# Kernel optimization log

Hardware: AMD Instinct MI355X
Metric: run time of the kernel (lower is better)

Reference implementation:

```python
"""One inference step of a hybrid streaming encoder trunk (YOCO-style dual path), DEPTH layers.

Layer pattern (DEPTH=2): layer 0 (mixer A) = RMSNorm + half-step SwiGLU FFN -> RMSNorm + multi-scale
causal pooling mixer -> RMSNorm + half-step SwiGLU FFN. The shared K/V and per-head log-forget values are
projected once from RMSNorm(residual after the last A layer). Layer 1 (mixer B) = half-step FFN ->
forgetting attention (own queries / output projection, shared K/V) -> half-step FFN. Final RMSNorm.

Inputs:
  x_prompt   (BATCH, SEQ, D_MODEL)            first SEQ frames of BATCH new streams (positions 0..SEQ-1)
  x_sample   (DEC_BATCH, DEC_SEQ, D_MODEL)    next frames of DEC_BATCH running streams (positions PAST_LEN..)
  cache_pool (N_A_LAYERS, DEC_BATCH, POOL_HIST, D_MODEL)  last POOL_HIST normalised pooling-mixer inputs
  cache_k    (DEC_BATCH, PAST_LEN, N_HEADS, HEAD_DIM)     shared keys of the PAST_LEN cached frames
  cache_v    (DEC_BATCH, PAST_LEN, N_HEADS, HEAD_DIM)     shared values
  cache_logf (DEC_BATCH, PAST_LEN, N_HEADS)               per-row, per-head log forget values
  followed by the weights.
Outputs (tuple):
  y_prompt     (BATCH, SEQ, D_MODEL)
  y_sample     (DEC_BATCH, DEC_SEQ, D_MODEL)
  pool_prompt  (N_A_LAYERS, BATCH, POOL_HIST, D_MODEL)     pooling state left by the prompt frames
  pool_sample  (N_A_LAYERS, DEC_BATCH, POOL_HIST, D_MODEL) updated pooling state of the sample streams
  k_prompt     (BATCH, SEQ, N_HEADS, HEAD_DIM)     new shared key rows of the prompt frames
  v_prompt     (BATCH, SEQ, N_HEADS, HEAD_DIM)
  logf_prompt  (BATCH, SEQ, N_HEADS)
  k_sample     (DEC_BATCH, DEC_SEQ, N_HEADS, HEAD_DIM) new shared key rows of the sample frames
  v_sample     (DEC_BATCH, DEC_SEQ, N_HEADS, HEAD_DIM)
  logf_sample  (DEC_BATCH, DEC_SEQ, N_HEADS)
"""
import jax, jax.numpy as jnp
from jax import lax

D_MODEL = 1024
BATCH = 2
SEQ = 8192
DEPTH = 2
DEC_BATCH = 8
DEC_SEQ = 64
PAST_LEN = 2048

N_A_LAYERS = DEPTH // 2
N_B_LAYERS = DEPTH - N_A_LAYERS
POOL_WINDOWS = (2, 4, 8, 16)
N_POOL_GROUPS = len(POOL_WINDOWS)
POOL_GROUP = D_MODEL // N_POOL_GROUPS
POOL_HIST = max(POOL_WINDOWS) - 1
N_HEADS = 16
HEAD_DIM = D_MODEL // N_HEADS
HD = N_HEADS * HEAD_DIM
D_FF = ((8 * D_MODEL // 3 + 127) // 128) * 128
Q_BLOCK = 128
RMS_EPS = 1e-6
FORGET_BIAS_INIT = 2.0


def _rms_norm(x, g):
    xf = x.astype(jnp.float32)
    y = xf * lax.rsqrt(jnp.mean(xf * xf, axis=-1, keepdims=True) + RMS_EPS)
    return (y * g.astype(jnp.float32)).astype(x.dtype)


def _swiglu(h, w_in, w_out):
    g, u = jnp.split(h @ w_in, 2, axis=-1)
    return (jax.nn.silu(g) * u) @ w_out


def _pool_mix(hist, u, pos0, w_pool, scale):
    B, T, D = u.shape
    full = jnp.concatenate([hist.astype(jnp.float32), u.astype(jnp.float32)], axis=1)
    cs = jnp.concatenate([jnp.zeros((B, 1, D), jnp.float32), jnp.cumsum(full, axis=1)], axis=1)
    P = POOL_HIST
    end = cs[:, P + 1:P + 1 + T]
    pos = pos0 + jnp.arange(T)
    outs = []
    for g, w in enumerate(POOL_WINDOWS):
        sl = slice(g * POOL_GROUP, (g + 1) * POOL_GROUP)
        start = cs[:, P + 1 - w:P + 1 - w + T, sl]
        cnt = jnp.minimum(pos + 1, w).astype(jnp.float32)[None, :, None]
        mean = (end[..., sl] - start) / cnt
        outs.append(mean - u[..., sl].astype(jnp.float32))
    d = jnp.stack(outs, axis=2).astype(u.dtype)
    y = jnp.einsum('btgc,gcd->btgd', d, w_pool).reshape(B, T, D)
    return y * scale


def _forget_attention(q, k, v, c_q, c_k):
    B, Tq = q.shape[0], q.shape[1]
    Tk = k.shape[1]
    scale = HEAD_DIM ** -0.5
    k_pos = jnp.arange(Tk)
    q_pos = jnp.arange(Tq) + (Tk - Tq)
    c_kT = jnp.transpose(c_k, (0, 2, 1))

    def block(args):
        qb, cqb, posb = args
        s = jnp.einsum('bqhd,bkhd->bhqk', qb, k, preferred_element_type=jnp.float32) * scale
        decay = jnp.transpose(cqb, (0, 2, 1))[..., None] - c_kT[:, :, None, :]
        mask = k_pos[None, :] <= posb[:, None]
        s = jnp.where(mask, s + decay, -jnp.inf)
        p = jax.nn.softmax(s, axis=-1)
        return jnp.einsum('bhqk,bkhd->bqhd', p.astype(v.dtype), v)

    if Tq <= Q_BLOCK:
        return block((q, c_q, q_pos))
    nb = Tq // Q_BLOCK
    qb = q.reshape(B, nb, Q_BLOCK, N_HEADS, HEAD_DIM).transpose(1, 0, 2, 3, 4)
    cqb = c_q.reshape(B, nb, Q_BLOCK, N_HEADS).transpose(1, 0, 2, 3)
    pb = q_pos.reshape(nb, Q_BLOCK)
    o = lax.map(block, (qb, cqb, pb))
    return o.transpose(1, 0, 2, 3, 4).reshape(B, Tq, N_HEADS, HEAD_DIM)


def _trunk(x, pool_hist, past, weights):
    (ln_ffn1, ln_mix, ln_ffn2, w_ffn_in, w_ffn_out, w_pool, pool_scale,
     ln_kv, w_kv, w_fgate, b_fgate, w_q, w_o, ln_final) = weights
    B, T, _ = x.shape
    pos0 = 0 if past is None else past[0].shape[1]
    new_pool = []
    k_all = v_all = c_k = c_q = None
    k_new = v_new = logf_new = None
    for l in range(DEPTH):
        x = x + 0.5 * _swiglu(_rms_norm(x, ln_ffn1[l]), w_ffn_in[l, 0], w_ffn_out[l, 0])
        u = _rms_norm(x, ln_mix[l])
        if l < N_A_LAYERS:
            hist = pool_hist[l].astype(u.dtype)
            x = x + _pool_mix(hist, u, pos0, w_pool[l], pool_scale[l])
            new_pool.append(jnp.concatenate([hist, u], axis=1)[:, -POOL_HIST:])
        else:
            j = l - N_A_LAYERS
            q = (u @ w_q[j]).reshape(B, T, N_HEADS, HEAD_DIM)
            o = _forget_attention(q, k_all, v_all, c_q, c_k)
            x = x + o.reshape(B, T, HD) @ w_o[j]
        x = x + 0.5 * _swiglu(_rms_norm(x, ln_ffn2[l]), w_ffn_in[l, 1], w_ffn_out[l, 1])
        if l == N_A_LAYERS - 1:
            kv_in = _rms_norm(x, ln_kv)
            kv = kv_in @ w_kv
            k_new = kv[..., :HD].reshape(B, T, N_HEADS, HEAD_DIM)
            v_new = kv[..., HD:].reshape(B, T, N_HEADS, HEAD_DIM)
            logf_new = jax.nn.log_sigmoid((kv_in @ w_fgate).astype(jnp.float32) + b_fgate.astype(jnp.float32))
            if past is None:
                k_all, v_all, logf_all = k_new, v_new, logf_new
            else:
                k_all = jnp.concatenate([past[0].astype(k_new.dtype), k_new], axis=1)
                v_all = jnp.concatenate([past[1].astype(v_new.dtype), v_new], axis=1)
                logf_all = jnp.concatenate([past[2].astype(jnp.float32), logf_new], axis=1)
            c_k = jnp.cumsum(logf_all, axis=1)
            c_q = c_k[:, -T:]
    y = _rms_norm(x, ln_final)
    return y, jnp.stack(new_pool), k_new, v_new, logf_new.astype(x.dtype)


def setup_inputs(seed: int = 0) -> dict:
    key = jax.random.key(seed)
    ks = jax.random.split(key, 24)

    def nrm(k, shape, scale):
        return jax.random.normal(k, shape, jnp.float32) * scale

    def gain(k, shape):
        return 1.0 + nrm(k, shape, 0.05)

    return {
        'x_prompt': nrm(ks[0], (BATCH, SEQ, D_MODEL), 1.0),
        'x_sample': nrm(ks[1], (DEC_BATCH, DEC_SEQ, D_MODEL), 1.0),
        'cache_pool': nrm(ks[2], (N_A_LAYERS, DEC_BATCH, POOL_HIST, D_MODEL), 1.0),
        'cache_k': nrm(ks[3], (DEC_BATCH, PAST_LEN, N_HEADS, HEAD_DIM), 1.0),
        'cache_v': nrm(ks[4], (DEC_BATCH, PAST_LEN, N_HEADS, HEAD_DIM), 1.0),
        'cache_logf': jax.nn.log_sigmoid(FORGET_BIAS_INIT + nrm(ks[5], (DEC_BATCH, PAST_LEN, N_HEADS), 1.0)),
        'ln_ffn1': gain(ks[6], (DEPTH, D_MODEL)),
        'ln_mix': gain(ks[7], (DEPTH, D_MODEL)),
        'ln_ffn2': gain(ks[8], (DEPTH, D_MODEL)),
        'w_ffn_in': nrm(ks[9], (DEPTH, 2, D_MODEL, 2 * D_FF), D_MODEL ** -0.5),
        'w_ffn_out': nrm(ks[10], (DEPTH, 2, D_FF, D_MODEL), D_FF ** -0.5),
        'w_pool': nrm(ks[11], (N_A_LAYERS, N_POOL_GROUPS, POOL_GROUP, POOL_GROUP), POOL_GROUP ** -0.5),
        'pool_scale': gain(ks[12], (N_A_LAYERS, D_MODEL)),
        'ln_kv': gain(ks[13], (D_MODEL,)),
        'w_kv': nrm(ks[14], (D_MODEL, 2 * HD), D_MODEL ** -0.5),
        'w_fgate': nrm(ks[15], (D_MODEL, N_HEADS), D_MODEL ** -0.5),
        'b_fgate': FORGET_BIAS_INIT + nrm(ks[16], (N_HEADS,), 0.1),
        'w_q': nrm(ks[17], (N_B_LAYERS, D_MODEL, HD), D_MODEL ** -0.5),
        'w_o': nrm(ks[18], (N_B_LAYERS, HD, D_MODEL), HD ** -0.5),
        'ln_final': gain(ks[19], (D_MODEL,)),
    }


def reference(x_prompt, x_sample, cache_pool, cache_k, cache_v, cache_logf,
              ln_ffn1, ln_mix, ln_ffn2, w_ffn_in, w_ffn_out, w_pool, pool_scale,
              ln_kv, w_kv, w_fgate, b_fgate, w_q, w_o, ln_final):
    weights = (ln_ffn1, ln_mix, ln_ffn2, w_ffn_in, w_ffn_out, w_pool, pool_scale,
               ln_kv, w_kv, w_fgate, b_fgate, w_q, w_o, ln_final)
    prompt_hist = jnp.zeros((N_A_LAYERS, x_prompt.shape[0], POOL_HIST, D_MODEL), x_prompt.dtype)
    y_prompt, pool_prompt, k_prompt, v_prompt, logf_prompt = _trunk(x_prompt, prompt_hist, None, weights)
    y_sample, pool_sample, k_sample, v_sample, logf_sample = _trunk(
        x_sample, cache_pool, (cache_k, cache_v, cache_logf), weights)
    return (y_prompt, y_sample, pool_prompt, pool_sample, k_prompt, v_prompt, logf_prompt,
            k_sample, v_sample, logf_sample)
```

## Files before the change

kernel.hip:

```cpp
#include <hip/hip_runtime.h>
#include <hip/hip_cooperative_groups.h>
#include <cstdio>
#include <cstdint>
#include <cmath>
namespace cg = cooperative_groups;
namespace pg8 {
#define PG8_LAS __attribute__((address_space(3)))
typedef unsigned short bf16_t;
typedef short bf16x8 __attribute__((ext_vector_type(8)));
typedef float f32x4 __attribute__((ext_vector_type(4)));
typedef unsigned u32x4 __attribute__((ext_vector_type(4)));
constexpr int BM = 256, BK = 64, HALF = 128, HTB = HALF * BK * 2  , STAGE_BYTES = 8 * HTB, NXCD = 8, WGM = 8;

__host__ __device__ __forceinline__ int lds_byte(int r, int c) { const int st = (r >> 4) * 2 + (c >> 5), rr = r & 15, cc = c & 31, ob = rr * 64 + cc * 2; return st * 1024 + (ob ^ (((ob >> 9) & 1) << 5)); }
__host__ __device__ __forceinline__ void stage_rc(int b, int& R, int& C) { const int st = b / 1024, sb = b % 1024, swz = sb ^ (((sb >> 9) & 1) << 5); R = (st >> 1) * 16 + swz / 64; C = (st & 1) * 32 + (swz % 64) / 2; }
__host__ __device__ __forceinline__ int perm32(int rho) { const int n = rho >> 4, i = rho & 15; return 8 * (i >> 2) + 4 * n + (i & 3); }

struct Unit { int pm, pn; };
struct Gemm { const bf16_t* A; const bf16_t* Bt; int K; int lda; size_t a_pn_step; };

struct StaticOrder {
    int nM, nN, nwg, G, c;
    __host__ __device__ void init(int M, int N, int G_, int c_) { nM = M / BM; nN = N / BM; nwg = nM * nN; G = G_; c = c_; }
    __host__ __device__ bool next(int i, Unit& u) const {
// ... 526 lines not shown
            { float a = fmaxf(p0[0], p1[0]);
#pragma unroll
              for (int r = 1; r < 16; ++r) a = fmaxf(a, fmaxf(p0[r], p1[r]));
              rm = fmaxf(a, __shfl_xor(a, 32)); }
            if (j == jd) {
                mref = rm;
#pragma unroll
                for (int r = 0; r < 16; ++r) { p0[r] -= rm; p1[r] -= rm; }
            } else if (__any(rm > 0.f)) {
                const float dl = fmaxf(rm, 0.f); mref += dl;
#pragma unroll
                for (int r = 0; r < 16; ++r) { p0[r] -= dl; p1[r] -= dl; }
                const float f = __builtin_amdgcn_exp2f(-dl); l *= f; if (hi == 0) wsf[r32] = f;
                asm volatile("s_waitcnt lgkmcnt(0)" ::: "memory");
#pragma unroll
                for (int d_ = 0; d_ < 2; ++d_)
#pragma unroll
                    for (int r = 0; r < 16; ++r) o[d_][r] *= wsf[crow(r, hi)];
            }
#pragma unroll
            for (int r = 0; r < 16; ++r) { p0[r] = __builtin_amdgcn_exp2f(p0[r]); p1[r] = __builtin_amdgcn_exp2f(p1[r]); }
            { const f32x16 ps = p0 + p1;
              const f32x4 s4 = ((f32x4){ps[0], ps[1], ps[2], ps[3]} + (f32x4){ps[4], ps[5], ps[6], ps[7]}) + ((f32x4){ps[8], ps[9], ps[10], ps[11]} + (f32x4){ps[12], ps[13], ps[14], ps[15]});
              l += (s4[0] + s4[1]) + (s4[2] + s4[3]); }
            u32x4 pw0, pw1, pw2, pw3;
            pw0 = (u32x4){cvtpk_s(p0[0], p0[1]), cvtpk_s(p0[2], p0[3]), cvtpk_s(p0[4], p0[5]), cvtpk_s(p0[6], p0[7])};
            pw1 = (u32x4){cvtpk_s(p0[8], p0[9]), cvtpk_s(p0[10], p0[11]), cvtpk_s(p0[12], p0[13]), cvtpk_s(p0[14], p0[15])};
            pw2 = (u32x4){cvtpk_s(p1[0], p1[1]), cvtpk_s(p1[2], p1[3]), cvtpk_s(p1[4], p1[5]), cvtpk_s(p1[6], p1[7])};
            pw3 = (u32x4){cvtpk_s(p1[8], p1[9]), cvtpk_s(p1[10], p1[11]), cvtpk_s(p1[12], p1[13]), cvtpk_s(p1[14], p1[15])};
            pv(o, vpo + (j & 1) * 8192, __builtin_bit_cast(bf16x8, pw0), __builtin_bit_cast(bf16x8, pw1), __builtin_bit_cast(bf16x8, pw2), __builtin_bit_cast(bf16x8, pw3));
            if (j == 0) done = true;
            else { const float cl = __uint_as_float(__builtin_amdgcn_readlane(__float_as_uint(bpre[3]), 15));
                const float ub = qkb + (cq - cl) - mref; if (!__any(ub > ATT_EXIT_LOG2)) done = true; }
        }
        if (lane == 0) flags[(j & 1) * 8 + wave] = done ? 1u : 0u;
        asm volatile("s_waitcnt lgkmcnt(0)" ::: "memory");
    }
    if (active) {
        l += __shfl_xor(l, 32);
        if (hi == 0) wsf[32 + r32] = l;
        asm volatile("s_waitcnt lgkmcnt(0)" ::: "memory");
        float rli[16];
#pragma unroll
        for (int r = 0; r < 16; ++r) rli[r] = 1.0f / wsf[32 + crow(r, hi)];
#pragma unroll
        for (int r = 0; r < 16; ++r) { const int orow = crow(r, hi);
#pragma unroll
            for (int d0 = 0; d0 < 2; ++d0) { const unsigned w = cvtpk_s(o[d0][r] * rli[r], 0.f); stg[orow * 64 + d0 * 32 + r32] = (bf16)(w & 0xffffu); } }
        asm volatile("s_waitcnt lgkmcnt(0)" ::: "memory");
        bf16* Op = Ob + (size_t)(32 * wave) * 1024;
#pragma unroll
        for (int i = 0; i < 4; ++i) { const int row = i * 8 + (lane >> 3), ch = lane & 7; const u32x4 v = *(const ALAS u32x4*)(stg + row * 64 + ch * 8); *(u32x4*)(Op + (size_t)row * 1024 + ch * 8) = v; }
        asm volatile("s_waitcnt lgkmcnt(0)" ::: "memory");
    }
#undef WG_DMA
}
#undef ATT_LOADK
#undef ATT_LOADV
}

constexpr int NWAVES = 8;
constexpr int DM = 1024, FF = 2816, NH = 16;
constexpr int MP = 16384, MS = 512, M = MP + MS;
constexpr int TP = 8192, TS = 64, PAST = 2048, TKS = PAST + TS;
constexpr float C2 = 0.125f * 1.4426950408889634f;
constexpr float LOG2E = 1.4426950408889634f;
#ifndef MK_N_LAUNCHES
#define MK_N_LAUNCHES 1
#endif
constexpr int NPHASE = 15;
#ifndef PROBE_P0_REPS
#define PROBE_P0_REPS 1
#endif
#ifndef PROBE_P3_REPS
#define PROBE_P3_REPS 1
#endif
#ifndef PROBE_P1_REPS
#define PROBE_P1_REPS 1
#endif
#ifndef PROBE_P2_REPS
#define PROBE_P2_REPS 1
#endif
#ifndef PROBE_P9_REPS
#define PROBE_P9_REPS 1
#endif
#ifndef PROBE_P7_REPS
#define PROBE_P7_REPS 1
#endif
#ifndef USE_XCD_BAR
#define USE_XCD_BAR 1
#endif
#ifndef RUNTIME_DELAY
#define RUNTIME_DELAY 0
#endif
#ifndef RUNTIME_USE_CG
#define RUNTIME_USE_CG 0
#endif
#ifndef PROBE_ATT_REPS
#define PROBE_ATT_REPS 1
#endif
constexpr size_t OFF_Y = 0, OFF_POOLP = 17301504, OFF_POOLS = 17332224, OFF_LFP = 51009536, OFF_LFS = 52320256, OUT_TOTAL = 52328448;
constexpr size_t MiB = 1u << 20;
constexpr size_t WS_BAR = 65536, WS_CNT = 131072;
constexpr size_t WS_KMX = 0, WS_SS = 1 * MiB, WS_CKLP = 3 * MiB, WS_CKLS = 4 * MiB, WS_WFG = 6 * MiB, WS_WPOOL = 7 * MiB;
constexpr size_t WS_WKVIN = 8 * MiB  , WS_WIN00 = 23 * MiB, WS_WIN01 = 34 * MiB, WS_WIN11 = 45 * MiB, WS_WOUT = 56 * MiB  ;
constexpr size_t WOUT_BYTES = (size_t)DM * FF * 2;
constexpr size_t WS_WQ = 78 * MiB, WS_WO = 80 * MiB, WS_XB = 82 * MiB, WS_ACT = 115 * MiB, WS_QO = WS_ACT, WS_DP = WS_ACT + 33 * MiB;
constexpr size_t WS_KB = 206 * MiB, WS_VB = 238 * MiB, WS_KS = 270 * MiB, WS_VS = 303 * MiB, WS_END = 336 * MiB;
static_assert(WS_WOUT + 4 * WOUT_BYTES <= WS_WQ && WS_XB + (size_t)M * DM * 2 <= WS_ACT && WS_ACT + (size_t)M * FF * 2 <= WS_KB && WS_DP + (size_t)M * DM * 2 <= WS_KB, "ws map");
static_assert(WS_KS + (size_t)8 * TKS * DM * 2 <= WS_VS && WS_VS + (size_t)8 * TKS * DM * 2 <= WS_END && WS_CKLS + (size_t)8 * 16 * TKS * 4 <= WS_WFG, "ws map 2");
constexpr int RING_BYTES = 131072, LDS_BYTES = 147456;

#define LAS __attribute__((address_space(3)))
typedef unsigned short bf16;
typedef unsigned v4u __attribute__((ext_vector_type(4)));
typedef unsigned v2u __attribute__((ext_vector_type(2)));
typedef float f32x4 __attribute__((ext_vector_type(4)));
typedef float f32x2 __attribute__((ext_vector_type(2)));
typedef short bf16x8 __attribute__((ext_vector_type(8)));
#define LDS_WAIT() asm volatile("s_waitcnt lgkmcnt(0)" ::: "memory")
__device__ __forceinline__ unsigned pk2(float lo, float hi) { return pg8::cvt_pk_bf16(lo, hi); }
__device__ __forceinline__ float wave_sum(float v) {
#pragma unroll
    for (int o = 1; o < 64; o <<= 1) v += __shfl_xor(v, o);
    return v;
}
__device__ __forceinline__ void tr_item(const float* W, int K, int N, bf16* WT, int k0, int n0, int drow0, const float* gain, int lane) {
    const int kg = lane >> 3, nl = lane & 7;
    const float* src = W + (size_t)(k0 + 8 * kg) * N + n0 + 4 * nl;
    f32x4 v[8];
#pragma unroll
    for (int i = 0; i < 8; ++i) v[i] = __builtin_nontemporal_load((const f32x4*)(src + (size_t)i * N));
    if (gain) { const f32x4 g0 = *(const f32x4*)(gain + k0 + 8 * kg), g1 = *(const f32x4*)(gain + k0 + 8 * kg + 4);
#pragma unroll
        for (int i = 0; i < 4; ++i) { v[i] = v[i] * g0[i]; v[4 + i] = v[4 + i] * g1[i]; } }
#pragma unroll
    for (int e = 0; e < 4; ++e) { v4u o; o.x = pk2(v[0][e], v[1][e]); o.y = pk2(v[2][e], v[3][e]); o.z = pk2(v[4][e], v[5][e]); o.w = pk2(v[6][e], v[7][e]);
        *(v4u*)(WT + (size_t)(drow0 + 4 * nl + e) * K + k0 + 8 * kg) = o; }
}
template <int W> __device__ __forceinline__ void pool_emit(const f32x4 (&u)[31], int posbase, int t0, bf16* dst  ) {
#pragma unroll
    for (int i = 0; i < 16; ++i) {
        f32x4 s = {0.f, 0.f, 0.f, 0.f};
#pragma unroll
        for (int j = W - 1; j >= 0; --j) s += u[15 + i - j];
        const int pos = posbase + t0 + i; const float cnt = (float)(pos + 1 < W ? pos + 1 : W);
        const f32x4 d = s / cnt - u[15 + i];
        v2u w; w.x = pk2(d[0], d[1]); w.y = pk2(d[2], d[3]);
        *(v2u*)(dst + (size_t)i * 256) = w;
    }
}

#define XB_TMO      128
#define XB_XCNT(j)  (256  + 64 * (j))
#define XB_XSUB(j)  (1280 + 64 * (j))
#define XB_XGEN(j)  (2304 + 64 * (j))
#define XB_TOP      3328
#define XB_TOPGEN   3392
#define XCD_BAR_WORDS 3456
#define XB_SPIN_CAP (1u << 18)

__device__ __forceinline__ unsigned xb_ld(unsigned* p)              { return __hip_atomic_load(p, __ATOMIC_RELAXED, __HIP_MEMORY_SCOPE_AGENT); }
__device__ __forceinline__ unsigned xb_add(unsigned* p, unsigned v) { return __hip_atomic_fetch_add(p, v, __ATOMIC_RELAXED, __HIP_MEMORY_SCOPE_AGENT); }
__device__ __forceinline__ unsigned xb_xcc_id() { return (unsigned)__builtin_amdgcn_s_getreg((3 << 11) | 20) & 0xFu; }
#define XB_SPIN(cond, bar) do { unsigned _sp = 0; while (cond) { __builtin_amdgcn_s_sleep(1); \
    if ((++_sp & 255u) == 0u) { if (xb_ld(&(bar)[XB_TMO])) break; if (_sp > XB_SPIN_CAP) { atomicAdd(&(bar)[XB_TMO], 1u); break; } } } } while (0)

struct XcdBarrier {
    unsigned* bar; unsigned x;
    volatile LAS unsigned* st;
};

__device__ __forceinline__ XcdBarrier xcd_barrier_post(unsigned* bar, volatile LAS unsigned* st) {
    XcdBarrier b; b.bar = bar; b.x = xb_xcc_id(); b.st = st;
    if (threadIdx.x == 0) (void)xb_add(&bar[XB_XCNT(b.x)], 1u);
    return b;
}
__device__ __forceinline__ void xcd_barrier_complete(unsigned* bar, unsigned x, unsigned& nloc, unsigned& nx) {
    const unsigned G = gridDim.x * gridDim.y * gridDim.z;
    unsigned sum, cnt, mine, sp = 0u;
    for (;;) {
        sum = 0u; cnt = 0u; mine = 0u;
#pragma unroll
        for (unsigned j = 0; j < 16; ++j) { const unsigned c = xb_ld(&bar[XB_XCNT(j)]); sum += c; cnt += (c > 0u) ? 1u : 0u; mine = (j == x) ? c : mine; }
        if (sum == G) break;
        __builtin_amdgcn_s_sleep(1);
        if ((++sp & 255u) == 0u) { if (xb_ld(&bar[XB_TMO])) break; if (sp > XB_SPIN_CAP) { atomicAdd(&bar[XB_TMO], 1u); break; } }
    }
    nloc = mine > 0u ? mine : 1u; nx = cnt > 0u ? cnt : 1u;
}

__device__ __forceinline__ void xcd_barrier(const XcdBarrier& b) {
    asm volatile("s_waitcnt vmcnt(0)" ::: "memory");
    __syncthreads();
    if (threadIdx.x == 0) {
        unsigned* bar = b.bar;
        __builtin_amdgcn_s_waitcnt(0);
        unsigned nloc = b.st[0], nx = b.st[1];
        if (nloc == 0u) { xcd_barrier_complete(bar, b.x, nloc, nx); b.st[0] = nloc; b.st[1] = nx; }
        const unsigned old = xb_add(&bar[XB_XSUB(b.x)], 1u);
        const unsigned gen = old / nloc;
        if (old + 1u == (gen + 1u) * nloc) {
            __builtin_amdgcn_fence(__ATOMIC_RELEASE, "agent");
            asm volatile("s_waitcnt vmcnt(0)" ::: "memory");
            const unsigned og = xb_add(&bar[XB_TOP], 1u);
            const unsigned tg = og / nx;
            if (og + 1u == (tg + 1u) * nx) xb_add(&bar[XB_TOPGEN], 1u);
            else XB_SPIN(xb_ld(&bar[XB_TOPGEN]) == tg, bar);
            __builtin_amdgcn_fence(__ATOMIC_ACQUIRE, "agent");
            xb_add(&bar[XB_XGEN(b.x)], 1u);
            asm volatile("s_waitcnt vmcnt(0)" ::: "memory");
        } else {
            XB_SPIN(xb_ld(&bar[XB_XGEN(b.x)]) == gen, bar);
            __builtin_amdgcn_fence(__ATOMIC_ACQUIRE, "agent");
            asm volatile("s_waitcnt vmcnt(0)" ::: "memory");
        }
    }
    __syncthreads();
}
#define GB_SUB(g) (64 * (g))
#define GB_GEN(g) (512 + 64 * (g))
#define GB_TOP 1024
#define GB_TOPGEN 1088
__device__ __forceinline__ void grp_barrier(unsigned* gb, int delay) {
    asm volatile("s_waitcnt vmcnt(0)" ::: "memory");
    __syncthreads();
    if (threadIdx.x == 0) {
        __builtin_amdgcn_fence(__ATOMIC_RELEASE, "agent");
        asm volatile("s_waitcnt vmcnt(0)" ::: "memory");
        for (int d_ = 0; d_ < delay; ++d_) __builtin_amdgcn_s_sleep(16);
        const unsigned g = blockIdx.x & 7u, nloc = gridDim.x >> 3;
        const unsigned old = xb_add(&gb[GB_SUB(g)], 1u), gen = old / nloc;
        if (old + 1u == (gen + 1u) * nloc) {
            const unsigned og = xb_add(&gb[GB_TOP], 1u), tg = og >> 3;
            if (og + 1u == (tg + 1u) * 8u) xb_add(&gb[GB_TOPGEN], 1u);
            else { unsigned sp = 0; while (xb_ld(&gb[GB_TOPGEN]) == tg) { __builtin_amdgcn_s_sleep(1); if (++sp > (1u << 24)) break; } }
            xb_add(&gb[GB_GEN(g)], 1u);
        } else { unsigned sp = 0; while (xb_ld(&gb[GB_GEN(g)]) == gen) { __builtin_amdgcn_s_sleep(1); if (++sp > (1u << 24)) break; } }
        __builtin_amdgcn_fence(__ATOMIC_ACQUIRE, "agent");
        asm volatile("s_waitcnt vmcnt(0)" ::: "memory");
    }
    __syncthreads();
}
struct Args { const float* in[20]; float* out; unsigned char* ws; int ph_lo, ph_hi, use_cg, pad; };

__global__ void __launch_bounds__(NWAVES * 64, 2) mega_fwd(Args args) {
    extern __shared__ __attribute__((aligned(16))) unsigned char lds_raw[];
    cg::grid_group grid = cg::this_grid();
    LAS unsigned char* lds = (LAS unsigned char*)lds_raw;
    const int tid = threadIdx.x, lane = tid & 63, wave = __builtin_amdgcn_readfirstlane(tid >> 6);
    const int G = gridDim.x, bx = blockIdx.x;
    const int gw = bx * NWAVES + wave, NGW = G * NWAVES;
    unsigned char* ws = args.ws; float* dout = args.out;
    const float* x_prompt = args.in[0]; const float* x_sample = args.in[1]; const float* cache_pool = args.in[2];
    const float* cache_k = args.in[3]; const float* cache_v = args.in[4]; const float* cache_logf = args.in[5];
    const float* ln_ffn1 = args.in[6]; const float* ln_mix = args.in[7]; const float* ln_ffn2 = args.in[8];
    const float* w_ffn_in = args.in[9]; const float* w_ffn_out = args.in[10]; const float* w_pool = args.in[11]; const float* pool_scale = args.in[12];
    const float* ln_kv = args.in[13]; const float* w_kv = args.in[14]; const float* w_fgate = args.in[15]; const float* b_fgate = args.in[16];
    const float* w_q = args.in[17]; const float* w_o = args.in[18]; const float* ln_final = args.in[19];
    unsigned* KMX = (unsigned*)(ws + WS_KMX); float* SS = (float*)(ws + WS_SS); float* CKLP = (float*)(ws + WS_CKLP); float* CKLS = (float*)(ws + WS_CKLS);
    bf16* WFG = (bf16*)(ws + WS_WFG); bf16* WPOOL = (bf16*)(ws + WS_WPOOL); bf16* WKVIN = (bf16*)(ws + WS_WKVIN);
    bf16* WIN00 = (bf16*)(ws + WS_WIN00); bf16* WIN01 = (bf16*)(ws + WS_WIN01); bf16* WIN11 = (bf16*)(ws + WS_WIN11);
    bf16* WQ = (bf16*)(ws + WS_WQ); bf16* WO = (bf16*)(ws + WS_WO); bf16* XB = (bf16*)(ws + WS_XB); bf16* ACT = (bf16*)(ws + WS_ACT); bf16* QO = (bf16*)(ws + WS_QO); bf16* DP = (bf16*)(ws + WS_DP); bf16* OB = DP;
    bf16* KB = (bf16*)(ws + WS_KB); bf16* VB = (bf16*)(ws + WS_VB); bf16* KS = (bf16*)(ws + WS_KS); bf16* VS = (bf16*)(ws + WS_VS);
    float* X32 = dout + OFF_Y;
    const int lo = args.ph_lo, hi = args.ph_hi;
#define IN(k) (lo <= (k) && (k) < hi)
    volatile LAS unsigned* MISC = (volatile LAS unsigned*)(lds + LDS_BYTES - 256);
    LAS unsigned* LCNT = (LAS unsigned*)(lds + LDS_BYTES - 1024);
    if (tid < 32) MISC[tid] = 0u;
    if (tid == 32) *LCNT = 0u;
    __syncthreads();
    unsigned* barw = (unsigned*)(ws + WS_BAR); unsigned* CNT = (unsigned*)(ws + WS_CNT);
    XcdBarrier bar; bar.bar = barw; bar.x = 0; bar.st = nullptr;
#define SEAM(k) do { if (IN(k) && IN((k) + 1)) { if ((k) == lo) { grid.sync(); bar = xcd_barrier_post(barw, MISC + 8); } else xcd_barrier(bar); } } while (0)
#define GEMM_PHASE(EPI, E, Aptr, Bptr, Kdim, LDA, PNSTEP, NCOLS) do { pg8::Gemm g_{(const pg8::bf16_t*)(Aptr), (const pg8::bf16_t*)(Bptr), (Kdim), (LDA), (size_t)(PNSTEP)}; \
        pg8::StaticOrder S_; S_.init(M, (NCOLS), G, bx); pg8::gemm_phase<EPI, pg8::StaticOrder, true, true>(lds, g_, S_, E); } while (0)

#define RIDE_PHASE(EPI, E, Bptr, NTILES, SLOT, WOUTP, BASE_LO, BASE_HI, OUT32) do {   \
        { pg8::Gemm g_{(const pg8::bf16_t*)XB, (const pg8::bf16_t*)(Bptr), DM, DM, (size_t)0}; pg8::RideOrder S_; S_.init((NTILES), bx); pg8::gemm_phase<EPI, pg8::RideOrder, true, true>(lds, g_, S_, E); } \
        if (bx >= 248) { const int s_ = bx - 248, pan_ = s_ >> 2; unsigned* cw_ = CNT + 128 * (SLOT) + 64 * pan_; \
            if (tid == 0) { unsigned sp_ = 0; while (__hip_atomic_load(cw_, __ATOMIC_RELAXED, __HIP_MEMORY_SCOPE_AGENT) < (unsigned)(NTILES) * 8u) { __builtin_amdgcn_s_sleep(2); if (++sp_ > (1u << 22)) break; } } \
            __syncthreads(); __builtin_amdgcn_fence(__ATOMIC_ACQUIRE, "agent"); asm volatile("s_waitcnt vmcnt(0)" ::: "memory"); \
            pg8::Gemm g2_{(const pg8::bf16_t*)ACT, (const pg8::bf16_t*)(WOUTP), FF, FF, (size_t)0}; pg8::OneUnit S2_{64 + pan_, s_ & 3}; \
            pg8::EpiRes E2_{(BASE_LO), (BASE_HI), (OUT32), XB, SS, nullptr, 0.5f}; pg8::gemm_phase<pg8::EpiRes, pg8::OneUnit, true, true>(lds, g2_, S2_, E2_); } } while (0)
#define GEMM_PROMPT(EPI, E, Aptr, Bptr, Kdim, LDA, NCOLS) do { pg8::Gemm g_{(const pg8::bf16_t*)(Aptr), (const pg8::bf16_t*)(Bptr), (Kdim), (LDA), (size_t)0}; \
        pg8::StaticOrder S_; S_.init(MP, (NCOLS), G, bx); pg8::gemm_phase<EPI, pg8::StaticOrder, true, true>(lds, g_, S_, E); } while (0)

#define FGATE_ROWS(IT0, IT1, W0, NW) do { \
        const int fr = lane & 15, fq = lane >> 4; \
        for (int it = (IT0) + (W0); it < (IT1); it += (NW)) { \
            const int row = it * 16 + fr; f32x4 acc = {0.f, 0.f, 0.f, 0.f}; \
            const bf16* ap = XB + (size_t)row * DM + 8 * fq; const bf16* bp = WFG + (size_t)fr * DM + 8 * fq; \
_Pragma("unroll 16") \
            for (int ks = 0; ks < 32; ++ks) { const bf16x8 av = *(const bf16x8*)(ap + 32 * ks), bv = *(const bf16x8*)(bp + 32 * ks); acc = __builtin_amdgcn_mfma_f32_16x16x32_bf16(bv, av, acc, 0, 0, 0); } \
            const float rs = pg8::row_rstd(SS, row); const f32x4 bb = *(const f32x4*)(b_fgate + 4 * fq); f32x4 lf; \
_Pragma("unroll") \
            for (int e = 0; e < 4; ++e) { const float z = acc[e] * rs + bb[e]; lf[e] = fminf(z, 0.f) - 0.6931471805599453f * __builtin_amdgcn_logf(1.0f + __builtin_amdgcn_exp2f(-1.4426950408889634f * fabsf(z))); }   \
            float* dp = (row < MP) ? dout + OFF_LFP + (size_t)row * 16 : dout + OFF_LFS + (size_t)(row - MP) * 16; \
            *(f32x4*)(dp + 4 * fq) = lf; \
        } \
    } while (0)

    if (IN(0)) for (int rep0 = 0; rep0 < PROBE_P0_REPS; ++rep0) {
        constexpr int I_IN = 16 * 176, I_OUT = 44 * 32, I_KV = 16 * 64, I_Q = 16 * 32, I_P = 4 * 8;
        constexpr int NITEMS = 4 * I_IN + 4 * I_OUT + I_KV + 2 * I_Q + 4 * I_P;
        for (int it = gw; it < NITEMS; it += NGW) {
            int r = it;
            if (r < 4 * I_IN) { const int f = r / I_IN; r -= f * I_IN; const int kb = r / 176, nb = r % 176, n0 = 32 * nb;
                const int drow = (n0 < FF) ? (n0 >> 7) * 256 + (n0 & 127) : ((n0 - FF) >> 7) * 256 + 128 + ((n0 - FF) & 127);
                bf16* dst = (f == 0) ? WIN00 : (f == 1) ? WIN01 : (f == 2) ? WKVIN + (size_t)2048 * DM : WIN11;
                const float* gain = ((f & 1) ? ln_ffn2 : ln_ffn1) + (f >> 1) * DM;
                tr_item(w_ffn_in + (size_t)f * DM * 2 * FF, DM, 2 * FF, dst, 64 * kb, n0, drow, gain, lane); continue; }
            r -= 4 * I_IN;
            if (r < 4 * I_OUT) { const int f = r / I_OUT; r -= f * I_OUT; const int kb = r / 32, nb = r % 32;
                tr_item(w_ffn_out + (size_t)f * FF * DM, FF, DM, (bf16*)(ws + WS_WOUT + f * WOUT_BYTES), 64 * kb, 32 * nb, 32 * nb, nullptr, lane); continue; }
            r -= 4 * I_OUT;
            if (r < I_KV) { const int kb = r / 64, nb = r % 64; tr_item(w_kv, DM, 2048, WKVIN, 64 * kb, 32 * nb, 32 * nb, ln_kv, lane); continue; }
            r -= I_KV;
            if (r < I_Q) { const int kb = r / 32, nb = r % 32; tr_item(w_q, DM, DM, WQ, 64 * kb, 32 * nb, 32 * nb, ln_mix + DM, lane); continue; }
            r -= I_Q;
            if (r < I_Q) { const int kb = r / 32, nb = r % 32; tr_item(w_o, DM, DM, WO, 64 * kb, 32 * nb, 32 * nb, nullptr, lane); continue; }
            r -= I_Q;
            { const int gq = r / I_P; r -= gq * I_P; const int kb = r / 8, nb = r % 8; tr_item(w_pool + (size_t)gq * 65536, 256, 256, WPOOL, 64 * kb, 32 * nb, gq * 256 + 32 * nb, nullptr, lane); }
        }
        for (int i = bx * 512 + tid; i < 16 * DM; i += G * 512) { const int n = i >> 10, k = i & 1023; WFG[i] = (bf16)(pk2(w_fgate[k * 16 + n] * ln_kv[k], 0.f) & 0xffffu); }
        if (bx == 0) { if (tid < 320) KMX[tid] = 0u; for (int i = tid; i < XCD_BAR_WORDS; i += 512) barw[i] = 0u; CNT[tid] = 0u; }
        for (int m0 = gw; m0 < M; m0 += 2 * NGW) {
            const int m1 = (m0 + NGW < M) ? m0 + NGW : m0;
            const float* xr0 = (m0 < MP) ? x_prompt + (size_t)m0 * DM : x_sample + (size_t)(m0 - MP) * DM;
            const float* xr1 = (m1 < MP) ? x_prompt + (size_t)m1 * DM : x_sample + (size_t)(m1 - MP) * DM;
            const f32x4* xv0 = (const f32x4*)xr0 + lane; const f32x4* xv1 = (const f32x4*)xr1 + lane; f32x4 v0[4], v1[4]; float s0 = 0.f, s1 = 0.f;
#pragma unroll
            for (int j = 0; j < 4; ++j) { v0[j] = __builtin_nontemporal_load(xv0 + 64 * j); v1[j] = __builtin_nontemporal_load(xv1 + 64 * j); }
#pragma unroll
            for (int j = 0; j < 4; ++j) { s0 += (v0[j].x * v0[j].x + v0[j].y * v0[j].y) + (v0[j].z * v0[j].z + v0[j].w * v0[j].w); s1 += (v1[j].x * v1[j].x + v1[j].y * v1[j].y) + (v1[j].z * v1[j].z + v1[j].w * v1[j].w); }
            s0 = wave_sum(s0); s1 = wave_sum(s1);
            v2u* o0 = (v2u*)(XB + (size_t)m0 * DM) + lane; v2u* o1 = (v2u*)(XB + (size_t)m1 * DM) + lane;
#pragma unroll
            for (int j = 0; j < 4; ++j) { v2u w; w.x = pk2(v0[j].x, v0[j].y); w.y = pk2(v0[j].z, v0[j].w); o0[64 * j] = w; w.x = pk2(v1[j].x, v1[j].y); w.y = pk2(v1[j].z, v1[j].w); o1[64 * j] = w; }
            if (lane < 16) { SS[(size_t)m0 * 16 + lane] = (lane == 0) ? s0 : 0.f; SS[(size_t)m1 * 16 + lane] = (lane == 0) ? s1 : 0.f; }
        }
    }
    SEAM(0);
    if (IN(1) && PROBE_P1_REPS > 1) { pg8::EpiSwiglu E{ACT, SS, 0, nullptr, LCNT}; GEMM_PROMPT(pg8::EpiSwiglu, E, XB, WIN00, DM, DM, 2 * FF); }
    if (IN(1)) { pg8::EpiSwiglu E{ACT, SS, 0, CNT + 128 * 0, LCNT}; RIDE_PHASE(pg8::EpiSwiglu, E, WIN00, 22, 0, ws + WS_WOUT, x_prompt, x_sample, (float*)nullptr); }
    SEAM(1);
    if (IN(2) && PROBE_P2_REPS > 1) { pg8::EpiRes E{x_prompt, x_sample, nullptr, XB, SS, nullptr, 0.5f}; GEMM_PROMPT(pg8::EpiRes, E, ACT, ws + WS_WOUT, FF, FF, DM); }
    if (IN(2)) { pg8::EpiRes E{x_prompt, x_sample, nullptr, XB, SS, nullptr, 0.5f}; GEMM_PROMPT(pg8::EpiRes, E, ACT, ws + WS_WOUT, FF, FF, DM); }
    SEAM(2);
    if (IN(3)) for (int rep3 = 0; rep3 < PROBE_P3_REPS; ++rep3) {
        LAS float* rsl = (LAS float*)lds;
        const int hb = tid >> 8, t2 = tid & 255;
        for (int it3 = 0; it3 < 3; ++it3) {
            const int item = 2 * bx + hb + 512 * it3; const bool valid = item < 1024 + 32;
            int sb = 0, ch = 0; if (item < 1024) { sb = item >> 9; ch = item & 511; } else if (valid) { const int r = item - 1024; sb = 2 + (r >> 2); ch = r & 3; }
            const bool prompt = sb < 2; const int T = prompt ? TP : TS, t0 = ch * 16, grow0 = prompt ? sb * TP : MP + (sb - 2) * TS;
            if (valid && t2 < 31) { const int t = t0 - 15 + t2; rsl[hb * 32 + t2] = (t >= 0) ? pg8::row_rstd(SS, grow0 + t) : 0.f; }
            __syncthreads();
            if (valid) {
                const int c = 4 * t2; const f32x4 g4 = *(const f32x4*)(ln_mix + c);
                f32x4 u[31];
#pragma unroll
                for (int i = 0; i < 31; ++i) { const int t = t0 - 15 + i;
                    if (t >= 0) { const v2u xw = *(const v2u*)(XB + (size_t)(grow0 + t) * DM + c); const float rs = rsl[hb * 32 + i];
                        u[i] = (f32x4){__uint_as_float(xw.x << 16), __uint_as_float(xw.x & 0xffff0000u), __uint_as_float(xw.y << 16), __uint_as_float(xw.y & 0xffff0000u)} * rs * g4; }
                    else if (!prompt) u[i] = *(const f32x4*)(cache_pool + (size_t)((sb - 2) * 15 + 15 + t) * DM + c);
                    else u[i] = (f32x4){0.f, 0.f, 0.f, 0.f}; }
                const int gq = c >> 8, posbase = prompt ? 0 : PAST;
                bf16* dst = DP + (size_t)gq * M * 256 + (size_t)(grow0 + t0) * 256 + (c & 255);
                if (gq == 0) pool_emit<2>(u, posbase, t0, dst); else if (gq == 1) pool_emit<4>(u, posbase, t0, dst); else if (gq == 2) pool_emit<8>(u, posbase, t0, dst); else pool_emit<16>(u, posbase, t0, dst);
                float* pout = dout + (prompt ? OFF_POOLP + (size_t)sb * 15 * DM : OFF_POOLS + (size_t)(sb - 2) * 15 * DM);
#pragma unroll
                for (int i = 0; i < 16; ++i) { const int t = t0 + i; if (t >= T - 15) *(f32x4*)(pout + (size_t)(t - (T - 15)) * DM + c) = u[15 + i]; }
            }
            __syncthreads();
        }
    }
    SEAM(3);
    if (IN(4)) { pg8::EpiRes E{nullptr, nullptr, nullptr, XB, SS, pool_scale, 1.0f}; GEMM_PHASE(pg8::EpiRes, E, DP, WPOOL, 256, 256, (size_t)M * 256 * 2, DM); }
    SEAM(4);
    if (IN(5)) { pg8::EpiSwiglu E{ACT, SS, 0, CNT + 128 * 1, LCNT}; RIDE_PHASE(pg8::EpiSwiglu, E, WIN01, 22, 1, ws + WS_WOUT + WOUT_BYTES, (const float*)nullptr, (const float*)nullptr, (float*)nullptr); }
    SEAM(5);
    if (IN(6)) { pg8::EpiRes E{nullptr, nullptr, nullptr, XB, SS, nullptr, 0.5f}; GEMM_PROMPT(pg8::EpiRes, E, ACT, ws + WS_WOUT + WOUT_BYTES, FF, FF, DM);
        FGATE_ROWS(MP / 16, M / 16, gw, NGW); }
    SEAM(6);
    if (IN(7) && PROBE_P7_REPS > 1) { pg8::EpiKVSwiglu E{pg8::EpiKV{dout, KB, VB, KS, VS, SS, KMX, nullptr}, pg8::EpiSwiglu{ACT, SS, 8, nullptr, LCNT}}; GEMM_PROMPT(pg8::EpiKVSwiglu, E, XB, WKVIN, DM, DM, 2048 + 2 * FF); }
    if (IN(7)) {
        pg8::EpiKVSwiglu E{pg8::EpiKV{dout, KB, VB, KS, VS, SS, KMX, CNT + 128 * 2}, pg8::EpiSwiglu{ACT, SS, 8, CNT + 128 * 2, LCNT}};
        RIDE_PHASE(pg8::EpiKVSwiglu, E, WKVIN, 30, 2, ws + WS_WOUT + 2 * WOUT_BYTES, (const float*)nullptr, (const float*)nullptr, (float*)nullptr);
        FGATE_ROWS(0, MP / 16, gw, NGW);
    }
    SEAM(7);
    if (IN(8)) {
        pg8::EpiRes E{nullptr, nullptr, nullptr, XB, SS, nullptr, 0.5f}; GEMM_PROMPT(pg8::EpiRes, E, ACT, ws + WS_WOUT + 2 * WOUT_BYTES, FF, FF, DM);
    }
    SEAM(8);
    if (IN(9)) for (int rep9 = 0; rep9 < PROBE_P9_REPS; ++rep9) { { pg8::EpiQ E{QO, SS, C2}; GEMM_PHASE(pg8::EpiQ, E, XB, WQ, DM, DM, 0, DM); }
        if (bx >= 8 && bx < 246) {
            LAS float* red = (LAS float*)lds;
            for (int ch = bx - 8; ch < 1024; ch += 238) {
                const int b = ch >> 7; float mx[4] = {0.f, 0.f, 0.f, 0.f};
                for (int i = 0; i < 2; ++i) {
                    const int r = ch * 16 + wave * 2 + i, s = r & 2047;
                    const f32x4* kx = (const f32x4*)(cache_k + (size_t)r * DM) + lane; const f32x4* vx = (const f32x4*)(cache_v + (size_t)r * DM) + lane;
                    f32x4 kv[4], vv[4];
#pragma unroll
                    for (int j = 0; j < 4; ++j) { kv[j] = __builtin_nontemporal_load(kx + 64 * j); vv[j] = __builtin_nontemporal_load(vx + 64 * j); }
                    v2u* ko = (v2u*)(KS + (size_t)(b * TKS + s) * DM) + lane; v2u* vo = (v2u*)(VS + (size_t)(b * TKS + s) * DM) + lane;
#pragma unroll
                    for (int j = 0; j < 4; ++j) { v2u w; w.x = pk2(kv[j].x, kv[j].y); w.y = pk2(kv[j].z, kv[j].w); ko[64 * j] = w; w.x = pk2(vv[j].x, vv[j].y); w.y = pk2(vv[j].z, vv[j].w); vo[64 * j] = w;
                        float n2 = (kv[j].x * kv[j].x + kv[j].y * kv[j].y) + (kv[j].z * kv[j].z + kv[j].w * kv[j].w); n2 += __shfl_xor(n2, 1); n2 += __shfl_xor(n2, 2); n2 += __shfl_xor(n2, 4);
                        mx[j] = fmaxf(mx[j], n2); }
                }
                if ((lane & 7) == 0) {
#pragma unroll
                    for (int j = 0; j < 4; ++j) red[(wave * 4 + j) * 8 + (lane >> 3)] = mx[j]; }
                __syncthreads();
                if (tid < 32) { float v = red[tid];
#pragma unroll
                    for (int w = 1; w < 8; ++w) v = fmaxf(v, red[w * 32 + tid]);
                    atomicMax(KMX + ((2 + b) * 16 + 4 * (tid >> 3) + ((tid & 7) >> 1)) * 2 + (tid & 1), __float_as_uint(v)); }
                __syncthreads();
            }
        }
        LAS f32x4* part4 = (LAS f32x4*)lds;
        for (int sb = G - 1 - bx; sb < 10; sb += G) {
            const bool prompt = sb < 2; const int b = prompt ? 0 : sb - 2, T = prompt ? TP : TKS, NCH = prompt ? 128 : 66, CH = prompt ? 64 : 32, c = tid >> 2, hq = tid & 3;
            const float* srcA = prompt ? dout + OFF_LFP + (size_t)sb * TP * 16 : cache_logf + (size_t)b * PAST * 16;
            const float* srcB = dout + OFF_LFS + (size_t)b * TS * 16 - (size_t)PAST * 16;
#define LF4_AT(t) (*(const f32x4*)((((prompt) || (t) < PAST) ? srcA : srcB) + (size_t)(t) * 16 + 4 * hq))
            f32x4 s = {0.f, 0.f, 0.f, 0.f};
            if (c < NCH) for (int t0 = c * CH; t0 < (c + 1) * CH; t0 += 16) { f32x4 v[16];
#pragma unroll
                for (int i = 0; i < 16; ++i) v[i] = LF4_AT(t0 + i);
#pragma unroll
                for (int i = 0; i < 16; ++i) s += v[i]; }
            part4[c * 4 + hq] = s; __syncthreads();
            if (c < NCH) {
                f32x4 run = {0.f, 0.f, 0.f, 0.f}; for (int cc = 0; cc < c; ++cc) run += part4[cc * 4 + hq];
                float* dst = (prompt ? CKLP + (size_t)(sb * 16 + 4 * hq) * TP : CKLS + (size_t)(b * 16 + 4 * hq) * TKS);
                for (int t0 = c * CH; t0 < (c + 1) * CH; t0 += 16) { f32x4 v[16];
#pragma unroll
                    for (int i = 0; i < 16; ++i) v[i] = LF4_AT(t0 + i);
#pragma unroll
                    for (int i = 0; i < 16; ++i) { run += v[i]; v[i] = run * LOG2E; }
#pragma unroll
                    for (int e = 0; e < 4; ++e)
#pragma unroll
                        for (int i = 0; i < 4; ++i) *(f32x4*)(dst + (size_t)e * T + t0 + 4 * i) = (f32x4){v[4 * i][e], v[4 * i + 1][e], v[4 * i + 2][e], v[4 * i + 3][e]}; }
            }
#undef LF4_AT
            __syncthreads();
        }
    }
    SEAM(9);
    if (IN(10)) {
        for (int rep = 0; rep < PROBE_ATT_REPS; ++rep)
        for (int gi = bx; gi < 1024 + 128; gi += G) {
            int qrow0, qbase, sb, h, nact; const bf16 *Kp, *Vp; const float* ckl;
            if (gi < 1024) { const int bh = gi >> 5, qb = gi & 31, b = bh >> 4; h = bh & 15; sb = b; qrow0 = b * TP + 256 * qb; qbase = 256 * qb; nact = 8;
                Kp = KB + (size_t)b * TP * DM + h * 64; Vp = VB + (size_t)b * TP * DM + h * 64; ckl = CKLP + (size_t)bh * TP; }
            else { const int bh = gi - 1024, b = bh >> 4; h = bh & 15; sb = 2 + b; qrow0 = MP + b * TS; qbase = PAST; nact = 2;
                Kp = KS + (size_t)b * TKS * DM + h * 64; Vp = VS + (size_t)b * TKS * DM + h * 64; ckl = CKLS + (size_t)bh * TKS; }
            const float kmaxn = __builtin_amdgcn_sqrtf(__uint_as_float(KMX[(sb * 16 + h) * 2]) + __uint_as_float(KMX[(sb * 16 + h) * 2 + 1]));
            att::wg_unit(QO + (size_t)qrow0 * DM + h * 64, OB + (size_t)qrow0 * DM + h * 64, Kp, Vp, ckl, qbase, nact, kmaxn, lds, wave, lane);
        }
        __syncthreads();
    }
    SEAM(10);
    if (IN(11)) { pg8::EpiRes E{nullptr, nullptr, nullptr, XB, SS, nullptr, 1.0f}; GEMM_PHASE(pg8::EpiRes, E, OB, WO, DM, DM, 0, DM); }
    SEAM(11);
    if (IN(12)) { pg8::EpiSwiglu E{ACT, SS, 0, CNT + 128 * 3, LCNT}; RIDE_PHASE(pg8::EpiSwiglu, E, WIN11, 22, 3, ws + WS_WOUT + 3 * WOUT_BYTES, (const float*)nullptr, (const float*)nullptr, (float*)nullptr); }
    SEAM(12);
    if (IN(13)) { pg8::EpiRes E{nullptr, nullptr, nullptr, XB, SS, nullptr, 0.5f}; GEMM_PROMPT(pg8::EpiRes, E, ACT, ws + WS_WOUT + 3 * WOUT_BYTES, FF, FF, DM); }
    SEAM(13);
    if (IN(14)) {
        for (int m0 = gw; m0 < M; m0 += 2 * NGW) {
            const int m1 = (m0 + NGW < M) ? m0 + NGW : m0;
            const v2u* xa = (const v2u*)(XB + (size_t)m0 * DM) + lane; const v2u* xb = (const v2u*)(XB + (size_t)m1 * DM) + lane; const f32x4* gv = (const f32x4*)ln_final + lane;
            v2u wa[4], wb[4];
#pragma unroll
            for (int j = 0; j < 4; ++j) { wa[j] = xa[64 * j]; wb[j] = xb[64 * j]; }
            const float ra = pg8::row_rstd(SS, m0), rb = pg8::row_rstd(SS, m1);
            f32x4* ya = (f32x4*)(X32 + (size_t)m0 * DM) + lane; f32x4* yb = (f32x4*)(X32 + (size_t)m1 * DM) + lane;
#pragma unroll
            for (int j = 0; j < 4; ++j) { const f32x4 g = gv[64 * j];
                __builtin_nontemporal_store((f32x4){__uint_as_float(wa[j].x << 16) * ra * g.x, __uint_as_float(wa[j].x & 0xffff0000u) * ra * g.y, __uint_as_float(wa[j].y << 16) * ra * g.z, __uint_as_float(wa[j].y & 0xffff0000u) * ra * g.w}, ya + 64 * j);
                __builtin_nontemporal_store((f32x4){__uint_as_float(wb[j].x << 16) * rb * g.x, __uint_as_float(wb[j].x & 0xffff0000u) * rb * g.y, __uint_as_float(wb[j].y << 16) * rb * g.z, __uint_as_float(wb[j].y & 0xffff0000u) * rb * g.w}, yb + 64 * j); }
        }
    }
#undef IN
#undef SEAM
#undef GEMM_PHASE
#undef GEMM_PROMPT
#undef RIDE_PHASE
#undef FGATE_ROWS
}

extern "C" void kernel_launch(void* const* d_in, const int* in_sizes, int n_in, void* d_out, int out_size, void* d_ws, size_t ws_size, hipStream_t stream) {
    static int grid = 0;
    if (grid == 0) {
        if (n_in != 20 || (size_t)out_size != OUT_TOTAL || ws_size < WS_END) { fprintf(stderr, "kernel_launch: unexpected shapes (n_in %d out %d ws %zu)\n", n_in, out_size, ws_size); grid = -1; return; }
        int dev = 0, cus = 0, per_cu = 0;
        if (hipGetDevice(&dev) != hipSuccess || hipDeviceGetAttribute(&cus, hipDeviceAttributeMultiprocessorCount, dev) != hipSuccess) { grid = -1; return; }
        if (hipFuncSetAttribute((const void*)mega_fwd, hipFuncAttributeMaxDynamicSharedMemorySize, LDS_BYTES) != hipSuccess) { fprintf(stderr, "kernel_launch: hipFuncSetAttribute failed\n"); grid = -1; return; }
        if (hipOccupancyMaxActiveBlocksPerMultiprocessor(&per_cu, (const void*)mega_fwd, NWAVES * 64, LDS_BYTES) != hipSuccess || per_cu < 1) { fprintf(stderr, "kernel_launch: occupancy query says %d\n", per_cu); (void)hipGetLastError(); grid = -1; return; }
        if (cus != 256) { fprintf(stderr, "kernel_launch: built for a 256-CU device (got %d)\n", cus); grid = -1; return; }
        grid = cus * 1;
    }
    if (grid < 0) return;
    Args a{};
    for (int i = 0; i < 20; ++i) a.in[i] = (const float*)d_in[i];
    a.out = (float*)d_out; a.ws = (unsigned char*)d_ws; a.use_cg = RUNTIME_USE_CG; a.pad = RUNTIME_DELAY;
#if MK_N_LAUNCHES == 1
    a.ph_lo = 0; a.ph_hi = NPHASE;
    void* kargs[] = {&a};
    hipError_t e = hipLaunchCooperativeKernel((const void*)mega_fwd, dim3(grid), dim3(NWAVES * 64), kargs, LDS_BYTES, stream);
    if (e != hipSuccess) fprintf(stderr, "cooperative launch failed: %s (grid %d)\n", hipGetErrorString(e), grid);
#else
    for (int p = 0; p < NPHASE; ++p) { a.ph_lo = p; a.ph_hi = p + 1; hipLaunchKernelGGL(mega_fwd, dim3(grid), dim3(NWAVES * 64), LDS_BYTES, stream, a); }
#endif
}
```

Measured before the change: 1.508 ms.

## Spread cache K/V conversion chunks into idle blocks of earlier GEMM phases

Moves the fp32-to-bf16 conversion of cached K/V (plus per-channel key norm max) out of phase 9. Chunks 0..559 now run on otherwise idle workgroups (bx 196-247 or 212-247) after the ride phases 1, 5 and 7. Phase 9 handles only the remaining chunks. The aim is to fill tail or idle blocks in the earlier phases and shorten phase 9, at the cost of extra memory traffic contending with those GEMM phases.

Measured after the change: 1.506 ms. About the same (-0.1%).

```diff
diff --git a/kernel.hip b/kernel.hip
--- a/kernel.hip
+++ b/kernel.hip
@@ -852,6 +852,31 @@
         } \
     } while (0)
 
+#define CONV_CHUNK(ch) do { LAS float* red = (LAS float*)lds; \
+                const int ch_ = (ch), b = ch_ >> 7; float mx[4] = {0.f, 0.f, 0.f, 0.f}; \
+                for (int i = 0; i < 2; ++i) { \
+                    const int r = ch_ * 16 + wave * 2 + i, s = r & 2047; \
+                    const f32x4* kx = (const f32x4*)(cache_k + (size_t)r * DM) + lane; const f32x4* vx = (const f32x4*)(cache_v + (size_t)r * DM) + lane; \
+                    f32x4 kv[4], vv[4]; \
+_Pragma("unroll") \
+                    for (int j = 0; j < 4; ++j) { kv[j] = __builtin_nontemporal_load(kx + 64 * j); vv[j] = __builtin_nontemporal_load(vx + 64 * j); } \
+                    v2u* ko = (v2u*)(KS + (size_t)(b * TKS + s) * DM) + lane; v2u* vo = (v2u*)(VS + (size_t)(b * TKS + s) * DM) + lane; \
+_Pragma("unroll") \
+                    for (int j = 0; j < 4; ++j) { v2u w; w.x = pk2(kv[j].x, kv[j].y); w.y = pk2(kv[j].z, kv[j].w); ko[64 * j] = w; w.x = pk2(vv[j].x, vv[j].y); w.y = pk2(vv[j].z, vv[j].w); vo[64 * j] = w; \
+                        float n2 = (kv[j].x * kv[j].x + kv[j].y * kv[j].y) + (kv[j].z * kv[j].z + kv[j].w * kv[j].w); n2 += __shfl_xor(n2, 1); n2 += __shfl_xor(n2, 2); n2 += __shfl_xor(n2, 4); \
+                        mx[j] = fmaxf(mx[j], n2); } \
+                } \
+                if ((lane & 7) == 0) { \
+_Pragma("unroll") \
+                    for (int j = 0; j < 4; ++j) red[(wave * 4 + j) * 8 + (lane >> 3)] = mx[j]; } \
+                __syncthreads(); \
+                if (tid < 32) { float v = red[tid]; \
+_Pragma("unroll") \
+                    for (int w = 1; w < 8; ++w) v = fmaxf(v, red[w * 32 + tid]); \
+                    atomicMax(KMX + ((2 + b) * 16 + 4 * (tid >> 3) + ((tid & 7) >> 1)) * 2 + (tid & 1), __float_as_uint(v)); } \
+                __syncthreads(); \
+    } while (0)
+
     if (IN(0)) for (int rep0 = 0; rep0 < PROBE_P0_REPS; ++rep0) {
         constexpr int I_IN = 16 * 176, I_OUT = 44 * 32, I_KV = 16 * 64, I_Q = 16 * 32, I_P = 4 * 8;
         constexpr int NITEMS = 4 * I_IN + 4 * I_OUT + I_KV + 2 * I_Q + 4 * I_P;
@@ -894,7 +919,8 @@
     }
     SEAM(0);
     if (IN(1) && PROBE_P1_REPS > 1) { pg8::EpiSwiglu E{ACT, SS, 0, nullptr, LCNT}; GEMM_PROMPT(pg8::EpiSwiglu, E, XB, WIN00, DM, DM, 2 * FF); }
-    if (IN(1)) { pg8::EpiSwiglu E{ACT, SS, 0, CNT + 128 * 0, LCNT}; RIDE_PHASE(pg8::EpiSwiglu, E, WIN00, 22, 0, ws + WS_WOUT, x_prompt, x_sample, (float*)nullptr); }
+    if (IN(1)) { pg8::EpiSwiglu E{ACT, SS, 0, CNT + 128 * 0, LCNT}; RIDE_PHASE(pg8::EpiSwiglu, E, WIN00, 22, 0, ws + WS_WOUT, x_prompt, x_sample, (float*)nullptr);
+        if (bx >= 196 && bx < 248) for (int k = 0; k < 4; ++k) CONV_CHUNK(0 + (bx - 196) + 52 * k); }
     SEAM(1);
     if (IN(2) && PROBE_P2_REPS > 1) { pg8::EpiRes E{x_prompt, x_sample, nullptr, XB, SS, nullptr, 0.5f}; GEMM_PROMPT(pg8::EpiRes, E, ACT, ws + WS_WOUT, FF, FF, DM); }
     if (IN(2)) { pg8::EpiRes E{x_prompt, x_sample, nullptr, XB, SS, nullptr, 0.5f}; GEMM_PROMPT(pg8::EpiRes, E, ACT, ws + WS_WOUT, FF, FF, DM); }
@@ -930,7 +956,8 @@
     SEAM(3);
     if (IN(4)) { pg8::EpiRes E{nullptr, nullptr, nullptr, XB, SS, pool_scale, 1.0f}; GEMM_PHASE(pg8::EpiRes, E, DP, WPOOL, 256, 256, (size_t)M * 256 * 2, DM); }
     SEAM(4);
-    if (IN(5)) { pg8::EpiSwiglu E{ACT, SS, 0, CNT + 128 * 1, LCNT}; RIDE_PHASE(pg8::EpiSwiglu, E, WIN01, 22, 1, ws + WS_WOUT + WOUT_BYTES, (const float*)nullptr, (const float*)nullptr, (float*)nullptr); }
+    if (IN(5)) { pg8::EpiSwiglu E{ACT, SS, 0, CNT + 128 * 1, LCNT}; RIDE_PHASE(pg8::EpiSwiglu, E, WIN01, 22, 1, ws + WS_WOUT + WOUT_BYTES, (const float*)nullptr, (const float*)nullptr, (float*)nullptr);
+        if (bx >= 196 && bx < 248) for (int k = 0; k < 4; ++k) CONV_CHUNK(208 + (bx - 196) + 52 * k); }
     SEAM(5);
     if (IN(6)) { pg8::EpiRes E{nullptr, nullptr, nullptr, XB, SS, nullptr, 0.5f}; GEMM_PROMPT(pg8::EpiRes, E, ACT, ws + WS_WOUT + WOUT_BYTES, FF, FF, DM);
         FGATE_ROWS(MP / 16, M / 16, gw, NGW); }
@@ -939,6 +966,7 @@
     if (IN(7)) {
         pg8::EpiKVSwiglu E{pg8::EpiKV{dout, KB, VB, KS, VS, SS, KMX, CNT + 128 * 2}, pg8::EpiSwiglu{ACT, SS, 8, CNT + 128 * 2, LCNT}};
         RIDE_PHASE(pg8::EpiKVSwiglu, E, WKVIN, 30, 2, ws + WS_WOUT + 2 * WOUT_BYTES, (const float*)nullptr, (const float*)nullptr, (float*)nullptr);
+        if (bx >= 212 && bx < 248) for (int k = 0; k < 4; ++k) CONV_CHUNK(416 + (bx - 212) + 36 * k);
         FGATE_ROWS(0, MP / 16, gw, NGW);
     }
     SEAM(7);
@@ -948,31 +976,7 @@
     SEAM(8);
     if (IN(9)) for (int rep9 = 0; rep9 < PROBE_P9_REPS; ++rep9) { { pg8::EpiQ E{QO, SS, C2}; GEMM_PHASE(pg8::EpiQ, E, XB, WQ, DM, DM, 0, DM); }
         if (bx >= 8 && bx < 246) {
-            LAS float* red = (LAS float*)lds;
-            for (int ch = bx - 8; ch < 1024; ch += 238) {
-                const int b = ch >> 7; float mx[4] = {0.f, 0.f, 0.f, 0.f};
-                for (int i = 0; i < 2; ++i) {
-                    const int r = ch * 16 + wave * 2 + i, s = r & 2047;
-                    const f32x4* kx = (const f32x4*)(cache_k + (size_t)r * DM) + lane; const f32x4* vx = (const f32x4*)(cache_v + (size_t)r * DM) + lane;
-                    f32x4 kv[4], vv[4];
-#pragma unroll
-                    for (int j = 0; j < 4; ++j) { kv[j] = __builtin_nontemporal_load(kx + 64 * j); vv[j] = __builtin_nontemporal_load(vx + 64 * j); }
-                    v2u* ko = (v2u*)(KS + (size_t)(b * TKS + s) * DM) + lane; v2u* vo = (v2u*)(VS + (size_t)(b * TKS + s) * DM) + lane;
-#pragma unroll
-                    for (int j = 0; j < 4; ++j) { v2u w; w.x = pk2(kv[j].x, kv[j].y); w.y = pk2(kv[j].z, kv[j].w); ko[64 * j] = w; w.x = pk2(vv[j].x, vv[j].y); w.y = pk2(vv[j].z, vv[j].w); vo[64 * j] = w;
-                        float n2 = (kv[j].x * kv[j].x + kv[j].y * kv[j].y) + (kv[j].z * kv[j].z + kv[j].w * kv[j].w); n2 += __shfl_xor(n2, 1); n2 += __shfl_xor(n2, 2); n2 += __shfl_xor(n2, 4);
-                        mx[j] = fmaxf(mx[j], n2); }
-                }
-                if ((lane & 7) == 0) {
-#pragma unroll
-                    for (int j = 0; j < 4; ++j) red[(wave * 4 + j) * 8 + (lane >> 3)] = mx[j]; }
-                __syncthreads();
-                if (tid < 32) { float v = red[tid];
-#pragma unroll
-                    for (int w = 1; w < 8; ++w) v = fmaxf(v, red[w * 32 + tid]);
-                    atomicMax(KMX + ((2 + b) * 16 + 4 * (tid >> 3) + ((tid & 7) >> 1)) * 2 + (tid & 1), __float_as_uint(v)); }
-                __syncthreads();
-            }
+            for (int ch = 560 + bx - 8; ch < 1024; ch += 238) CONV_CHUNK(ch);
         }
         LAS f32x4* part4 = (LAS f32x4*)lds;
         for (int sb = G - 1 - bx; sb < 10; sb += G) {
@@ -1045,6 +1049,7 @@
 #undef GEMM_PHASE
 #undef GEMM_PROMPT
 #undef RIDE_PHASE
+#undef CONV_CHUNK
 #undef FGATE_ROWS
 }
 
```
